# Kernel optimization log

Hardware: AMD Instinct MI355X
Metric: run time of the kernel (lower is better)

Reference implementation:

```python
"""One inference step of a hybrid decoder trunk (DEPTH layers) serving two request groups with the same weights.

Layer (pre-RMSNorm, plain residual adds):
  x = x + 1/2 * SwiGLU_1(RMSNorm(x))                      # macaron half-step FFN before mixing
  h = RMSNorm(x); z = h @ w_in                            # ONE combined input projection
  z -> [q (8x64) | k (2x64) | v (2x64) | u (512) | gv (512)] # columns partitioned among head groups
  head group A: sliding-window (128) GQA with rotary + learned per-head sinks, banded 128-query blocks
  head group B: chunked gMLP spatial gating, chunks of 128: gelu(u) * (tril(W_s) @ RMSNorm(gelu(gv)) + b)
  x = x + w_out @ concat(RMSNorm(A), RMSNorm(B))           # ONE output projection
  x = x + 1/2 * SwiGLU_2(RMSNorm(x))                      # macaron half-step FFN after mixing
Final RMSNorm after the stack.

Inputs:
  x_prompt    (BATCH, SEQ, D_MODEL)            positions 0..SEQ-1
  x_sample    (DEC_BATCH, DEC_SEQ, D_MODEL)    positions PAST_LEN..PAST_LEN+DEC_SEQ-1
  cache_k_win (DEPTH, DEC_BATCH, min(WINDOW,PAST_LEN), N_KV, HEAD_DIM)  rotated keys of the last window positions
  cache_v_win (DEPTH, DEC_BATCH, min(WINDOW,PAST_LEN), N_KV, HEAD_DIM)
  weights (leading DEPTH axis except norm_final)
Outputs (tuple):
  y_prompt          (BATCH, SEQ, D_MODEL)
  y_sample          (DEC_BATCH, DEC_SEQ, D_MODEL)
  new_k_win_prompt  (DEPTH, BATCH, min(WINDOW,SEQ), N_KV, HEAD_DIM)
  new_v_win_prompt  (DEPTH, BATCH, min(WINDOW,SEQ), N_KV, HEAD_DIM)
  new_k_win_sample  (DEPTH, DEC_BATCH, min(WINDOW,PAST_LEN), N_KV, HEAD_DIM)
  new_v_win_sample  (DEPTH, DEC_BATCH, min(WINDOW,PAST_LEN), N_KV, HEAD_DIM)
  new_gv_prompt     (DEPTH, BATCH, CHUNK, G_HEADS, G_DIM)   gMLP v rows of the prompt's last chunk
  new_gv_sample     (DEPTH, DEC_BATCH, DEC_SEQ, G_HEADS, G_DIM)  gMLP v rows of the new chunk opened at PAST_LEN
"""
import jax, jax.numpy as jnp
from jax import lax

D_MODEL = 1024
BATCH = 4
SEQ = 4096
DEPTH = 1
DEC_BATCH = 128
DEC_SEQ = 4
PAST_LEN = 16384

D_MIX = D_MODEL
D_ATTN = D_MIX // 2
D_GMLP = D_MIX - D_ATTN
HEAD_DIM = 64
N_HEADS = D_ATTN // HEAD_DIM
N_KV = 2
GQA = N_HEADS // N_KV
WINDOW = 128
ROPE_THETA = 10000.0
CHUNK = 128
G_DIM = 64
G_HEADS = D_GMLP // G_DIM
D_FF = 2816
EPS = 1e-6
Q_W = N_HEADS * HEAD_DIM
KV_W = N_KV * HEAD_DIM
D_IN = Q_W + 2 * KV_W + 2 * D_GMLP


def _rmsnorm(x, g):
    xf = x.astype(jnp.float32)
    y = xf * lax.rsqrt(jnp.mean(xf * xf, axis=-1, keepdims=True) + EPS)
    return (y * g.astype(jnp.float32)).astype(x.dtype)


def _rope(x, pos):
    inv_freq = ROPE_THETA ** (-jnp.arange(0, HEAD_DIM, 2, dtype=jnp.float32) / HEAD_DIM)
    ang = pos.astype(jnp.float32)[:, None] * inv_freq[None, :]
    c = jnp.cos(ang)[:, None, :]
    s = jnp.sin(ang)[:, None, :]
    xf = x.astype(jnp.float32)
    x1, x2 = xf[..., :HEAD_DIM // 2], xf[..., HEAD_DIM // 2:]
    return jnp.concatenate([x1 * c - x2 * s, x2 * c + x1 * s], axis=-1).astype(x.dtype)


def _ffn_half(x, g, wg, wu, wd):
    h = _rmsnorm(x, g)
    return x + 0.5 * ((jax.nn.silu(h @ wg) * (h @ wu)) @ wd)


def _in_proj(h, w_in, g_v):
    z = h @ w_in
    lead = z.shape[:-1]
    i1 = Q_W
    i2 = i1 + KV_W
    i3 = i2 + KV_W
    i4 = i3 + D_GMLP
    q = z[..., :i1].reshape(*lead, N_HEADS, HEAD_DIM)
    k = z[..., i1:i2].reshape(*lead, N_KV, HEAD_DIM)
    v = z[..., i2:i3].reshape(*lead, N_KV, HEAD_DIM)
    u = jax.nn.gelu(z[..., i3:i4])
    gv = _rmsnorm(jax.nn.gelu(z[..., i4:]), g_v).reshape(*lead, G_HEADS, G_DIM)
    return q, k, v, u, gv


def _sink_attend(q, k, v, valid, sinks):
    s = jnp.einsum('...qkgd,...skd->...kgqs', q, k).astype(jnp.float32) * (HEAD_DIM ** -0.5)
    s = jnp.where(valid, s, -jnp.inf)
    sink = jnp.broadcast_to(sinks.astype(jnp.float32).reshape(N_KV, GQA, 1, 1), s.shape[:-1] + (1,))
    p = jax.nn.softmax(jnp.concatenate([s, sink], axis=-1), axis=-1)[..., :-1]
    return jnp.einsum('...kgqs,...skd->...qkgd', p.astype(v.dtype), v)


def _swa_prompt(q, k, v, sinks):
    B, S = q.shape[:2]
    nb = S // WINDOW
    qb = q.reshape(B, nb, WINDOW, N_KV, GQA, HEAD_DIM)
    kp = jnp.pad(k, ((0, 0), (WINDOW, 0), (0, 0), (0, 0)))
    vp = jnp.pad(v, ((0, 0), (WINDOW, 0), (0, 0), (0, 0)))
    kb = jnp.concatenate([kp[:, :S].reshape(B, nb, WINDOW, N_KV, HEAD_DIM),
                          k.reshape(B, nb, WINDOW, N_KV, HEAD_DIM)], axis=2)
    vb = jnp.concatenate([vp[:, :S].reshape(B, nb, WINDOW, N_KV, HEAD_DIM),
                          v.reshape(B, nb, WINDOW, N_KV, HEAD_DIM)], axis=2)
    qi = jnp.arange(WINDOW)
    sj = jnp.arange(2 * WINDOW)
    n = jnp.arange(nb)
    dist = WINDOW + qi[:, None] - sj[None, :]
    kpos = (n[:, None] - 1) * WINDOW + sj[None, :]
    valid = ((dist >= 0) & (dist < WINDOW))[None] & (kpos >= 0)[:, None, :]
    o = _sink_attend(qb, kb, vb, valid[None, :, None, None], sinks)
    return o.reshape(B, S, Q_W)


def _swa_sample(q, k_all, v_all, kpos, qpos, sinks):
    Bd, T = q.shape[:2]
    qg = q.reshape(Bd, T, N_KV, GQA, HEAD_DIM)
    dist = qpos[:, None] - kpos[None, :]
    valid = (dist >= 0) & (dist < WINDOW)
    o = _sink_attend(qg, k_all, v_all, valid, sinks)
    return o.reshape(Bd, T, Q_W)


def _gmlp(u, gv, ws, b_s):
    B, L = u.shape[:2]
    c = min(L, CHUNK)
    vb = gv.reshape(B, L // c, c, G_HEADS, G_DIM)
    mixed = jnp.einsum('hts,bnshd->bnthd', ws[:, :c, :c], vb) + b_s[:, :c].T[None, None, :, :, None]
    return u * mixed.reshape(B, L, D_GMLP)


def _out_proj(ya, yg, g_a, g_g, w_out):
    return jnp.concatenate([_rmsnorm(ya, g_a), _rmsnorm(yg, g_g)], axis=-1) @ w_out


def setup_inputs(seed: int = 0) -> dict:
    key = jax.random.key(seed)
    ks = jax.random.split(key, 24)
    f32 = jnp.float32
    w_buf = min(WINDOW, PAST_LEN)

    def nrm(k, shape, scale):
        return jax.random.normal(k, shape, f32) * scale

    def gain(k, shape):
        return 1.0 + 0.02 * jax.random.normal(k, shape, f32)

    return {
        "x_prompt": nrm(ks[0], (BATCH, SEQ, D_MODEL), 1.0),
        "x_sample": nrm(ks[1], (DEC_BATCH, DEC_SEQ, D_MODEL), 1.0),
        "cache_k_win": nrm(ks[2], (DEPTH, DEC_BATCH, w_buf, N_KV, HEAD_DIM), 1.0),
        "cache_v_win": nrm(ks[3], (DEPTH, DEC_BATCH, w_buf, N_KV, HEAD_DIM), 1.0),
        "norm_ffn1": gain(ks[4], (DEPTH, D_MODEL)),
        "ffn1_gate": nrm(ks[5], (DEPTH, D_MODEL, D_FF), D_MODEL ** -0.5),
        "ffn1_up": nrm(ks[6], (DEPTH, D_MODEL, D_FF), D_MODEL ** -0.5),
        "ffn1_down": nrm(ks[7], (DEPTH, D_FF, D_MODEL), D_FF ** -0.5),
        "norm_mix": gain(ks[8], (DEPTH, D_MODEL)),
        "w_in": nrm(ks[9], (DEPTH, D_MODEL, D_IN), D_MODEL ** -0.5),
        "attn_sinks": nrm(ks[10], (DEPTH, N_HEADS), 0.5),
        "gmlp_v_norm": gain(ks[11], (DEPTH, D_GMLP)),
        "gmlp_w_s": nrm(ks[12], (DEPTH, G_HEADS, CHUNK, CHUNK), CHUNK ** -0.5),
        "gmlp_b_s": gain(ks[13], (DEPTH, G_HEADS, CHUNK)),
        "norm_attn_out": gain(ks[14], (DEPTH, D_ATTN)),
        "norm_gmlp_out": gain(ks[15], (DEPTH, D_GMLP)),
        "w_out": nrm(ks[16], (DEPTH, D_MIX, D_MODEL), D_MIX ** -0.5),
        "norm_ffn2": gain(ks[17], (DEPTH, D_MODEL)),
        "ffn2_gate": nrm(ks[18], (DEPTH, D_MODEL, D_FF), D_MODEL ** -0.5),
        "ffn2_up": nrm(ks[19], (DEPTH, D_MODEL, D_FF), D_MODEL ** -0.5),
        "ffn2_down": nrm(ks[20], (DEPTH, D_FF, D_MODEL), D_FF ** -0.5),
        "norm_final": gain(ks[21], (D_MODEL,)),
    }


def reference(x_prompt, x_sample, cache_k_win, cache_v_win, norm_ffn1, ffn1_gate, ffn1_up, ffn1_down,
              norm_mix, w_in, attn_sinks, gmlp_v_norm, gmlp_w_s, gmlp_b_s, norm_attn_out, norm_gmlp_out,
              w_out, norm_ffn2, ffn2_gate, ffn2_up, ffn2_down, norm_final):
    S = x_prompt.shape[1]
    T = x_sample.shape[1]
    w_buf = cache_k_win.shape[2]
    pos_p = jnp.arange(S, dtype=jnp.int32)
    pos_s = PAST_LEN + jnp.arange(T, dtype=jnp.int32)
    kpos_s = jnp.concatenate([PAST_LEN - w_buf + jnp.arange(w_buf, dtype=jnp.int32), pos_s])
    tril = jnp.tril(jnp.ones((CHUNK, CHUNK), dtype=bool))

    hp, hs = x_prompt, x_sample
    kwp, vwp, kws, vws, gvp, gvs = [], [], [], [], [], []
    for l in range(DEPTH):
        hp = _ffn_half(hp, norm_ffn1[l], ffn1_gate[l], ffn1_up[l], ffn1_down[l])
        hs = _ffn_half(hs, norm_ffn1[l], ffn1_gate[l], ffn1_up[l], ffn1_down[l])
        ws = jnp.where(tril, gmlp_w_s[l], jnp.zeros((), gmlp_w_s.dtype))

        q, k, v, u, gv = _in_proj(_rmsnorm(hp, norm_mix[l]), w_in[l], gmlp_v_norm[l])
        q = _rope(q, pos_p)
        k = _rope(k, pos_p)
        ya = _swa_prompt(q, k, v, attn_sinks[l])
        yg = _gmlp(u, gv, ws, gmlp_b_s[l])
        hp = hp + _out_proj(ya, yg, norm_attn_out[l], norm_gmlp_out[l], w_out[l])
        kwp.append(k[:, -min(WINDOW, S):])
        vwp.append(v[:, -min(WINDOW, S):])
        gvp.append(gv[:, -CHUNK:])

        q, k, v, u, gv = _in_proj(_rmsnorm(hs, norm_mix[l]), w_in[l], gmlp_v_norm[l])
        q = _rope(q, pos_s)
        k = _rope(k, pos_s)
        k_all = jnp.concatenate([cache_k_win[l].astype(k.dtype), k], axis=1)
        v_all = jnp.concatenate([cache_v_win[l].astype(v.dtype), v], axis=1)
        ya = _swa_sample(q, k_all, v_all, kpos_s, pos_s, attn_sinks[l])
        yg = _gmlp(u, gv, ws, gmlp_b_s[l])
        hs = hs + _out_proj(ya, yg, norm_attn_out[l], norm_gmlp_out[l], w_out[l])
        kws.append(k_all[:, -w_buf:])
        vws.append(v_all[:, -w_buf:])
        gvs.append(gv)

        hp = _ffn_half(hp, norm_ffn2[l], ffn2_gate[l], ffn2_up[l], ffn2_down[l])
        hs = _ffn_half(hs, norm_ffn2[l], ffn2_gate[l], ffn2_up[l], ffn2_down[l])

    y_prompt = _rmsnorm(hp, norm_final)
    y_sample = _rmsnorm(hs, norm_final)
    return (y_prompt, y_sample, jnp.stack(kwp), jnp.stack(vwp), jnp.stack(kws), jnp.stack(vws),
            jnp.stack(gvp), jnp.stack(gvs))
```

## Files before the change

kernel.hip:

```cpp
#include <hip/hip_runtime.h>
#include <cstdio>
#include <cstdint>
#include <cmath>
namespace pg8 {
#define PG8_LAS __attribute__((address_space(3)))
typedef unsigned short bf16_t;
typedef short bf16x8 __attribute__((ext_vector_type(8)));
typedef float f32x4 __attribute__((ext_vector_type(4)));
typedef unsigned u32x4 __attribute__((ext_vector_type(4)));
constexpr int BM = 256, BK = 64, HALF = 128, HTB = HALF * BK * 2  , STAGE_BYTES = 8 * HTB, NXCD = 8, WGM = 8;

__host__ __device__ __forceinline__ int lds_byte(int r, int c) { const int st = (r >> 4) * 2 + (c >> 5), rr = r & 15, cc = c & 31, ob = rr * 64 + cc * 2; return st * 1024 + (ob ^ (((ob >> 9) & 1) << 5)); }
__host__ __device__ __forceinline__ void stage_rc(int b, int& R, int& C) { const int st = b / 1024, sb = b % 1024, swz = sb ^ (((sb >> 9) & 1) << 5); R = (st >> 1) * 16 + swz / 64; C = (st & 1) * 32 + (swz % 64) / 2; }
__host__ __device__ __forceinline__ int perm32(int rho) { const int n = rho >> 4, i = rho & 15; return 8 * (i >> 2) + 4 * n + (i & 3); }

struct Unit { int pm, pn; };
struct Gemm { const bf16_t* A; const bf16_t* Bt; int M, N, K; };

struct StaticOrder {
    int nM, nN, nwg, G, c;
    __host__ __device__ void init(int M, int N, int G_, int c_) { nM = M / BM; nN = N / BM; nwg = nM * nN; G = G_; c = c_; }
    __host__ __device__ bool next(int i, Unit& u) const {
        const long L = (long)i * G + c; if (L >= nwg) return false;
        int wgid = (int)L; { const int q = nwg / NXCD, r = nwg % NXCD, xcd = wgid % NXCD, off = wgid / NXCD; wgid = (xcd < r ? xcd * (q + 1) : r * (q + 1) + (xcd - r) * q) + off; }
        const int nig = WGM * nN, gid = wgid / nig, fm = gid * WGM, gsz = (nM - fm) < WGM ? (nM - fm) : WGM;
        u.pm = fm + ((wgid % nig) % gsz); u.pn = (wgid % nig) / gsz; return true;
    }
    __device__ __forceinline__ void a_ready(const Unit&) const {}
    __device__ __forceinline__ void done(const Unit&) const {}
};

__device__ __forceinline__ unsigned cvt_pk_bf16(float lo, float hi) { unsigned r; asm volatile("v_cvt_pk_bf16_f32 %0, %1, %2" : "=v"(r) : "v"(lo), "v"(hi)); return r; }
typedef float f32x2 __attribute__((ext_vector_type(2)));
constexpr float LOG2E = 1.4426950408889634f;
constexpr float RMS_EPS = 1e-6f;
__device__ __forceinline__ float xsum4(float s) { s += __shfl_xor(s, 16); s += __shfl_xor(s, 32); return s; }
__device__ __forceinline__ float row_rscale16(const float* ss, int row, int fq) {
    const f32x4 v = *(const f32x4*)(ss + (size_t)row * 16 + 4 * fq);
    const float s = xsum4((v[0] + v[1]) + (v[2] + v[3]));
    return __builtin_amdgcn_rsqf(s * (1.0f / 1024.0f) + RMS_EPS);
}
__device__ __forceinline__ float silu_mul(float g, float u) { return g * u * __builtin_amdgcn_rcpf(1.0f + __builtin_amdgcn_exp2f(-LOG2E * g)); }
__device__ __forceinline__ float gelu_tanh(float x) {
    const float t = x * (1.0f + 0.044715f * x * x);
    return x * __builtin_amdgcn_rcpf(1.0f + __builtin_amdgcn_exp2f(-2.0f * 0.7978845608028654f * LOG2E * t));
}
__device__ __forceinline__ u32x4 pack8(const f32x4& a, const f32x4& b) { u32x4 w; w.x = cvt_pk_bf16(a[0], a[1]); w.y = cvt_pk_bf16(a[2], a[3]); w.z = cvt_pk_bf16(b[0], b[1]); w.w = cvt_pk_bf16(b[2], b[3]); return w; }

template <bool SCALED> struct EpiSwiGLU {
    static constexpr bool PERM = true, AFTER_DRAIN = false;
    bf16_t* H; int ldh; const float* ss;
    __device__ __forceinline__ void operator()(const f32x4 (&acc)[2][2][4][2], const Unit& u, int wr, int wc, int fr, int fq) const {
        const int row0 = u.pm * BM + wr * 64 + fr, col0 = u.pn * HALF + wc * 32 + 8 * fq;
#pragma unroll
        for (int ai = 0; ai < 2; ++ai)
#pragma unroll
            for (int m = 0; m < 4; ++m) { const int row = row0 + ai * HALF + m * 16;
                float rs = 1.0f; if (SCALED) rs = row_rscale16(ss, row, fq);
                f32x4 h[2];
#pragma unroll
                for (int n = 0; n < 2; ++n) { const f32x4 g = acc[ai][0][m][n] * rs, v = acc[ai][1][m][n] * rs;
#pragma unroll
                    for (int i = 0; i < 4; ++i) h[n][i] = silu_mul(g[i], v[i]); }
                *(u32x4*)(H + (size_t)row * ldh + col0) = pack8(h[0], h[1]); }
    }
};

template <bool WB> struct EpiRes {
    static constexpr bool PERM = true, AFTER_DRAIN = false;
    const float* res_p; const float* res_s;
    int split_pm; float* X; bf16_t* XB; float* ss; float scale;
    __device__ __forceinline__ float apply4(int row, int col, const f32x4& v) const {
        const size_t off = (size_t)row * 1024 + col; const f32x4 r = *(const f32x4*)(res_s + off); const f32x4 o = r + v * scale;
        *(f32x4*)(X + off) = o;
        if (WB) { typedef unsigned u32x2_ __attribute__((ext_vector_type(2))); u32x2_ w; w.x = cvt_pk_bf16(o[0], o[1]); w.y = cvt_pk_bf16(o[2], o[3]); *(u32x2_*)(XB + off) = w; }
        return (o[0] * o[0] + o[1] * o[1]) + (o[2] * o[2] + o[3] * o[3]);
    }
    __device__ __forceinline__ void operator()(const f32x4 (&acc)[2][2][4][2], const Unit& u, int wr, int wc, int fr, int fq) const {
        const int row0 = u.pm * BM + wr * 64 + fr, col0 = u.pn * BM + wc * 32 + 8 * fq;
        const float* rb = (u.pm < split_pm) ? res_p : res_s;
#pragma unroll
        for (int ai = 0; ai < 2; ++ai)
#pragma unroll
            for (int m = 0; m < 4; ++m) { const int row = row0 + ai * HALF + m * 16; const size_t off = (size_t)row * 1024 + col0; float q = 0.f;
#pragma unroll
                for (int bj = 0; bj < 2; ++bj) {
                    const f32x4 r0 = *(const f32x4*)(rb + off + bj * HALF), r1 = *(const f32x4*)(rb + off + bj * HALF + 4);
                    const f32x4 o0 = r0 + acc[ai][bj][m][0] * scale, o1 = r1 + acc[ai][bj][m][1] * scale;
                    q += (o0[0] * o0[0] + o0[1] * o0[1]) + (o0[2] * o0[2] + o0[3] * o0[3]); q += (o1[0] * o1[0] + o1[1] * o1[1]) + (o1[2] * o1[2] + o1[3] * o1[3]);
                    *(f32x4*)(X + off + bj * HALF) = o0; *(f32x4*)(X + off + bj * HALF + 4) = o1;
                    if (WB) *(u32x4*)(XB + off + bj * HALF) = pack8(o0, o1); }
                q = xsum4(q);
                if (fq == 0) ss[(size_t)row * 16 + u.pn * 4 + wc] = q; }
    }
};

struct EpiInProj {
    static constexpr bool PERM = true, AFTER_DRAIN = false;
    bf16_t* Z; const float* ss1; const float* rope; float* ssv; float* outb; long o_kp, o_ks, d_p, d_s;
    __device__ __forceinline__ void operator()(const f32x4 (&acc)[2][2][4][2], const Unit& u, int wr, int wc, int fr, int fq) const {
        const int row0 = u.pm * BM + wr * 64 + fr, pn = u.pn, cb = pn * BM + wc * 64 + 8 * fq;
        const bool rot = (pn < 2) || (pn == 2 && wc < 2);
#pragma unroll
        for (int ai = 0; ai < 2; ++ai)
#pragma unroll
            for (int m = 0; m < 4; ++m) { const int row = row0 + ai * HALF + m * 16;
                const float rs = row_rscale16(ss1, row, fq);
                f32x4 a0 = acc[ai][0][m][0] * rs, a1 = acc[ai][0][m][1] * rs, b0 = acc[ai][1][m][0] * rs, b1 = acc[ai][1][m][1] * rs;
                if (rot) {
                    const int pi = (row < 16384) ? (row & 4095) : (4096 + (row & 3));
                    const float* ct = rope + (size_t)pi * 64 + 8 * fq;
                    const f32x4 c0 = *(const f32x4*)(ct), c1 = *(const f32x4*)(ct + 4), s0 = *(const f32x4*)(ct + 32), s1 = *(const f32x4*)(ct + 36);
                    const f32x4 x0 = a0 * c0 - b0 * s0, x1 = a1 * c1 - b1 * s1, y0 = b0 * c0 + a0 * s0, y1 = b1 * c1 + a1 * s1;
                    a0 = x0; a1 = x1; b0 = y0; b1 = y1;
                    if (pn < 2) { const float qs = 0.125f * LOG2E; a0 = a0 * qs; a1 = a1 * qs; b0 = b0 * qs; b1 = b1 * qs; }
                } else if (pn >= 3) {
#pragma unroll
                    for (int i = 0; i < 4; ++i) { a0[i] = gelu_tanh(a0[i]); a1[i] = gelu_tanh(a1[i]); b0[i] = gelu_tanh(b0[i]); b1[i] = gelu_tanh(b1[i]); }
                    if (pn >= 5) {
                        float q = (a0[0] * a0[0] + a0[1] * a0[1]) + (a0[2] * a0[2] + a0[3] * a0[3]); q += (a1[0] * a1[0] + a1[1] * a1[1]) + (a1[2] * a1[2] + a1[3] * a1[3]);
                        q += (b0[0] * b0[0] + b0[1] * b0[1]) + (b0[2] * b0[2] + b0[3] * b0[3]); q += (b1[0] * b1[0] + b1[1] * b1[1]) + (b1[2] * b1[2] + b1[3] * b1[3]);
                        q = xsum4(q);
                        if (fq == 0) ssv[(size_t)row * 8 + (pn - 5) * 4 + wc] = q; }
                }
                if (pn == 2) {
                    const bool smp = (u.pm >= 64); float* ob = outb + (smp ? o_ks : o_kp) + ((wc >= 2) ? (smp ? d_s : d_p) : 0); const int kvh = wc & 1; bool wr_ = false; size_t o = 0;
                    if (u.pm >= 64) { const int bs = (row - 16384) >> 2, t = row & 3; o = ((size_t)(bs * 128 + 124 + t) * 2 + kvh) * 64 + 8 * fq; wr_ = true; }
                    else if ((u.pm & 15) == 15 && ai == 1) { const int bp = row >> 12, t = (row & 4095) - 3968; o = ((size_t)(bp * 128 + t) * 2 + kvh) * 64 + 8 * fq; wr_ = true; }
                    if (wr_) { *(f32x4*)(ob + o) = a0; *(f32x4*)(ob + o + 4) = a1; *(f32x4*)(ob + o + 32) = b0; *(f32x4*)(ob + o + 36) = b1; }
                }
                bf16_t* zr = Z + (size_t)row * 1792 + cb;
                *(u32x4*)(zr) = pack8(a0, a1); *(u32x4*)(zr + 32) = pack8(b0, b1); }
    }
};
template <class Epi, class Sched, bool ALIGN_EPI = false, bool SP2 = false>
__device__ __forceinline__ void gemm_phase(PG8_LAS unsigned char* lds, const Gemm g, const Sched& S, const Epi& E) {
    const int tid = threadIdx.x, wid = __builtin_amdgcn_readfirstlane(tid >> 6), lane = tid & 63, wr = wid >> 2, wc = wid & 3, fr = lane & 15, fq = lane >> 4;
    const int K = g.K, nt = K / BK;
    unsigned voffA[2], voffB[2];
#pragma unroll
// ... 51 lines not shown
            const char* a1 = cA + (size_t)(t + 1) * kstep;
            const char* a2 = last ? nA : cA + (size_t)(t + 2) * kstep; const char* b2 = last ? nB : cB + (size_t)(t + 2) * kstep;
            const char* a3 = a2 + kstep; const char* b3 = b2 + kstep;
            if (last && has_next) S.a_ready(nxt);
            if constexpr (SP2) {
            PG8_LDB(B0, 0, 0); PG8_LDB(B1, 0, 1); PG8_SCHED; PG8_LDA(At, 0, 0); PG8_STAGE(PG8_SA(1, 1), a1 + hstep, voffA);
            PG8_WAIT_V(8); PG8_WAIT_L(0); PG8_BAR; PG8_MMA(0, 0, At, B0); PG8_MMA(0, 1, At, B1); PG8_BAR; PG8_SCHED;
            PG8_LDA(At, 0, 1); PG8_STAGE(PG8_SB(0, 0), b2, voffB); PG8_STAGE(PG8_SB(0, 1), b2 + hstep, voffB); PG8_STAGE(PG8_SA(0, 0), a2, voffA);
            PG8_WAIT_V(8); PG8_WAIT_L(0); PG8_BAR; PG8_MMA(1, 0, At, B0); PG8_MMA(1, 1, At, B1); PG8_BAR; PG8_SCHED;
            PG8_LDB(B0, 1, 0); PG8_LDB(B1, 1, 1); PG8_SCHED; PG8_LDA(At, 1, 0); PG8_STAGE(PG8_SA(0, 1), a2 + hstep, voffA);
            PG8_WAIT_V(8); PG8_WAIT_L(0); PG8_BAR; PG8_MMA(0, 0, At, B0); PG8_MMA(0, 1, At, B1); PG8_BAR; PG8_SCHED;
            PG8_LDA(At, 1, 1); PG8_STAGE(PG8_SB(1, 0), b3, voffB); PG8_STAGE(PG8_SB(1, 1), b3 + hstep, voffB); PG8_STAGE(PG8_SA(1, 0), a3, voffA);
            PG8_WAIT_V(8); PG8_WAIT_L(0); PG8_BAR; PG8_MMA(1, 0, At, B0); PG8_MMA(1, 1, At, B1); PG8_BAR; PG8_SCHED;
            } else {
            PG8_LDB(B0, 0, 0); PG8_SCHED; PG8_LDA(At, 0, 0); PG8_STAGE(PG8_SA(1, 1), a1 + hstep, voffA);
            PG8_WAIT_L(8); PG8_BAR; PG8_WAIT_L(0); PG8_MMA(0, 0, At, B0); PG8_BAR; PG8_SCHED;
            PG8_LDB(B1, 0, 1); PG8_STAGE(PG8_SB(0, 0), b2, voffB);
            PG8_BAR; PG8_WAIT_L(0); PG8_MMA(0, 1, At, B1); PG8_BAR;
            PG8_LDA(At, 0, 1); PG8_STAGE(PG8_SA(0, 0), a2, voffA);
            PG8_BAR; PG8_WAIT_L(0); PG8_MMA(1, 0, At, B0); PG8_BAR; PG8_SCHED;
            PG8_STAGE(PG8_SB(0, 1), b2 + hstep, voffB);
            PG8_WAIT_V(6); PG8_BAR; PG8_MMA(1, 1, At, B1); PG8_BAR;
            PG8_LDB(B0, 1, 0); PG8_SCHED; PG8_LDA(At, 1, 0); PG8_STAGE(PG8_SA(0, 1), a2 + hstep, voffA);
            PG8_WAIT_L(8); PG8_BAR; PG8_WAIT_L(0); PG8_MMA(0, 0, At, B0); PG8_BAR; PG8_SCHED;
            PG8_LDB(B1, 1, 1); PG8_STAGE(PG8_SB(1, 0), b3, voffB);
            PG8_BAR; PG8_WAIT_L(0); PG8_MMA(0, 1, At, B1); PG8_BAR;
            PG8_LDA(At, 1, 1); PG8_STAGE(PG8_SA(1, 0), a3, voffA);
            PG8_BAR; PG8_WAIT_L(0); PG8_MMA(1, 0, At, B0); PG8_BAR; PG8_SCHED;
            PG8_STAGE(PG8_SB(1, 1), b3 + hstep, voffB);
            PG8_WAIT_V(6); PG8_BAR; PG8_MMA(1, 1, At, B1); PG8_BAR;
            }
        }
        if constexpr (ALIGN_EPI) { if (wr == 0) PG8_BAR; }
        if constexpr (!Epi::AFTER_DRAIN) { E(acc, cur, wr, wc, fr, fq); S.done(cur); }
        if (!has_next) break;
#pragma unroll
        for (int a = 0; a < 2; ++a)
#pragma unroll
            for (int b = 0; b < 2; ++b)
#pragma unroll
                for (int m = 0; m < 4; ++m)
#pragma unroll
                    for (int n = 0; n < 2; ++n) acc[a][b][m][n] = (f32x4){0.f, 0.f, 0.f, 0.f};
        cur = nxt; cA = nA; cB = nB; ++ui;
        if constexpr (ALIGN_EPI) { if (wr == 1) PG8_BAR; }
    }
    PG8_WAIT_V(0);
    if constexpr (!ALIGN_EPI) { if (wr == 0) PG8_BAR; }
    PG8_BAR;
    if constexpr (Epi::AFTER_DRAIN) { E.fused(acc, cur, wr, wc, fr, fq, lds, wid, lane); S.done(cur); }
#undef PG8_SA
#undef PG8_SB
#undef PG8_STAGE
#undef PG8_LDA
#undef PG8_LDB
#undef PG8_MMA
#undef PG8_WAIT_V
#undef PG8_WAIT_L
#undef PG8_BAR
#undef PG8_SCHED
}
}

#ifndef PG8_SP2
#define PG8_SP2 true
#endif
#ifndef PG8_ALIGN
#define PG8_ALIGN true
#endif
#ifndef MK_N_LAUNCHES
#define MK_N_LAUNCHES 1
#endif
constexpr int NWAVES = 8;
constexpr int N_PHASES = 9;
constexpr int N_LAUNCHES = MK_N_LAUNCHES;
constexpr int DM = 1024, FF = 2816, NGU = 2 * FF, DIN = 1792;
constexpr int MP = 16384, MS = 512, M = MP + MS;
constexpr int ZQ = 0, ZK = 512, ZV = 640, ZU = 768, ZG = 1280;
constexpr float EPS = 1e-6f, LOG2E_F = 1.4426950408889634f;
constexpr size_t O_Y = 0, O_KP = 17301504, O_VP = 17367040, O_KS = 17432576, O_VS = 19529728, O_GP = 21626880, O_GS = 21889024, O_END = 22151168;
constexpr size_t MiB = 1u << 20;
constexpr size_t WS_CTL = 0, CTL_ZERO_BYTES = 1 * MiB;
constexpr size_t WS_WGU1 = 1 * MiB, WS_WD1 = 12 * MiB, WS_WIN = 18 * MiB, WS_WOUT = 22 * MiB, WS_WGU2 = 24 * MiB, WS_WD2 = 35 * MiB;
constexpr size_t WS_TRIL = 41 * MiB, WS_ROPE = 42 * MiB, WS_SS1 = 44 * MiB, WS_SS2 = 46 * MiB, WS_SS3 = 48 * MiB, WS_SSV = 50 * MiB;
constexpr size_t WS_XB = 52 * MiB;
constexpr size_t WS_H = 86 * MiB;
constexpr size_t WS_Z = WS_H, WS_AO = WS_H + (size_t)M * DIN * 2;
constexpr size_t WS_END = WS_H + (size_t)M * FF * 2;
static_assert(WS_AO + (size_t)M * DM * 2 <= WS_END && WS_END <= 256 * MiB && WS_XB + (size_t)M * DM * 2 <= WS_H, "d_ws map");
static_assert(WS_WGU1 + (size_t)NGU * DM * 2 <= WS_WD1 && WS_WD1 + (size_t)DM * FF * 2 <= WS_WIN && WS_WIN + (size_t)DIN * DM * 2 <= WS_WOUT && WS_WGU2 + (size_t)NGU * DM * 2 <= WS_WD2 && WS_WD2 + (size_t)DM * FF * 2 <= WS_TRIL, "weights map");
static_assert(WS_ROPE + 4100 * 64 * 4 <= WS_SS1 && WS_SS1 + (size_t)M * 64 <= WS_SS2 && WS_SSV + (size_t)M * 32 <= WS_XB, "small tables map");
constexpr int CW_TMO = 0, CW_CODE = 1, CW_BAR = 4096;
constexpr int RING_OFF = 0, PHASE_BYTES = 139264;
constexpr int XCH_OFF = 135168;
constexpr int LDSCTL_OFF = PHASE_BYTES, MISC_OFF = LDSCTL_OFF + 320;
constexpr int LDS_BYTES = 147456;
// ... 149 lines not shown
    LAS float* scr = (LAS float*)(F.lds + RING_OFF + F.wave * 16384);
    const int gw = F.vcu * NWAVES + F.wave, NGW = F.G * NWAVES;
    bf16* Wgu1 = (bf16*)(F.ws + WS_WGU1); bf16* Wd1 = (bf16*)(F.ws + WS_WD1); bf16* Win = (bf16*)(F.ws + WS_WIN); bf16* Wout = (bf16*)(F.ws + WS_WOUT); bf16* Wgu2 = (bf16*)(F.ws + WS_WGU2); bf16* Wd2 = (bf16*)(F.ws + WS_WD2);
    constexpr int I_GU = (DM / 64) * (FF / 32), I_D = (FF / 64) * (DM / 32), I_IN = (DM / 64) * (DIN / 32), I_OUT = (DM / 64) * (DM / 32);
    constexpr int NITEMS = 4 * I_GU + 2 * I_D + I_IN + I_OUT;
    for (int it = gw; it < NITEMS; it += NGW) {
        int r = it;
        if (r < I_GU) { p0_transpose_item(F.in[5], DM, FF, Wgu1, 1, nullptr, scr, r, F.lane); continue; } r -= I_GU;
        if (r < I_GU) { p0_transpose_item(F.in[6], DM, FF, Wgu1, 2, nullptr, scr, r, F.lane); continue; } r -= I_GU;
        if (r < I_D) { p0_transpose_item(F.in[7], FF, DM, Wd1, 0, nullptr, scr, r, F.lane); continue; } r -= I_D;
        if (r < I_IN) { p0_transpose_item(F.in[9], DM, DIN, Win, 3, F.in[8], scr, r, F.lane); continue; } r -= I_IN;
        if (r < I_OUT) { p0_transpose_item(F.in[16], DM, DM, Wout, 0, nullptr, scr, r, F.lane); continue; } r -= I_OUT;
        if (r < I_GU) { p0_transpose_item(F.in[18], DM, FF, Wgu2, 1, F.in[17], scr, r, F.lane); continue; } r -= I_GU;
        if (r < I_GU) { p0_transpose_item(F.in[19], DM, FF, Wgu2, 2, F.in[17], scr, r, F.lane); continue; } r -= I_GU;
        p0_transpose_item(F.in[20], FF, DM, Wd2, 0, nullptr, scr, r, F.lane);
    }
    bf16* XB = (bf16*)(F.ws + WS_XB);
    for (int m = gw; m < M; m += NGW) { const float* xr = (m < MP) ? F.in[0] + (size_t)m * DM : F.in[1] + (size_t)(m - MP) * DM; rms_row_to_bf16(F.lane, xr, F.in[4], XB + (size_t)m * DM); }
    float* rope = (float*)(F.ws + WS_ROPE);
    const int gt = F.vcu * (NWAVES * 64) + F.tid, NGT = F.G * NWAVES * 64;
    for (int e = gt; e < 4100 * 32; e += NGT) { const int pi = e >> 5, i = e & 31; const int pos = pi < 4096 ? pi : 16384 + (pi - 4096);
        const float ang = (float)pos * c_inv_freq[i]; float sn, cs; sincos_d(ang, sn, cs); rope[pi * 64 + i] = cs; rope[pi * 64 + 32 + i] = sn; }
    bf16* tril = (bf16*)(F.ws + WS_TRIL);
    for (int e = gt; e < 8 * 128 * 128; e += NGT) { const int s = e & 127, t = (e >> 7) & 127; tril[e] = (bf16)f2bf(s <= t ? F.in[12][e] : 0.f); }
}

constexpr int KVS = 160;
constexpr int GVS = 1056;
typedef short v4i16_t __attribute__((ext_vector_type(4)));
__device__ __forceinline__ s16x4 vtr(LAS const unsigned char* p) { return __builtin_bit_cast(s16x4, __builtin_amdgcn_ds_read_tr16_b64_v4i16((LAS v4i16_t*)p)); }
__device__ __forceinline__ unsigned cvtpk(float lo, float hi) { unsigned r; asm volatile("v_cvt_pk_bf16_f32 %0, %1, %2" : "=v"(r) : "v"(lo), "v"(hi)); return r; }
#define MFMA16(a, b, c) __builtin_amdgcn_mfma_f32_16x16x32_bf16((a), (b), (c), 0, 0, 0)
template <int K, class Epi> __device__ __forceinline__ void mini_gemm(LAS unsigned char* lds, const bf16* A, const bf16* Bt, int rowbase, int tile, const Epi& E, int tid, int wave, int lane) {
    constexpr int KW = K / 8, NKS = KW / 32; static_assert(KW % 32 == 0, "K / 8 must be a multiple of 32");
    const int rt = tile >> 4, ct = tile & 15, g = lane >> 4, fr = lane & 15;
    const bf16* ap = A + (size_t)(rt * 32 + fr) * K + wave * KW + 8 * g;
    const bf16* bp = Bt + (size_t)(ct * 64 + fr) * K + wave * KW + 8 * g;
    f32x4 acc[2][4];
#pragma unroll
    for (int i = 0; i < 2; ++i)
#pragma unroll
        for (int c = 0; c < 4; ++c) acc[i][c] = (f32x4){0.f, 0.f, 0.f, 0.f};
#pragma unroll
    for (int ks = 0; ks < NKS; ++ks) { bf16x8 a[2], b[4];
#pragma unroll
        for (int i = 0; i < 2; ++i) a[i] = *(const GAS bf16x8*)(ap + (size_t)i * 16 * K + ks * 32);
#pragma unroll
        for (int c = 0; c < 4; ++c) b[c] = *(const GAS bf16x8*)(bp + (size_t)c * 16 * K + ks * 32);
#pragma unroll
        for (int i = 0; i < 2; ++i)
#pragma unroll
            for (int c = 0; c < 4; ++c) acc[i][c] = MFMA16(b[c], a[i], acc[i][c]); }
    LAS f32x4* P = (LAS f32x4*)lds;
#pragma unroll
    for (int i = 0; i < 2; ++i)
#pragma unroll
        for (int c = 0; c < 4; ++c) P[((wave * 2 + i) * 4 + c) * 64 + lane] = acc[i][c];
    __syncthreads();
    const int r = tid >> 4, cg = tid & 15; const int src = (((r >> 4) * 4 + (cg >> 2)) * 64) + (r & 15) + 16 * (cg & 3);
    f32x4 sum = P[src];
#pragma unroll
    for (int w = 1; w < 8; ++w) sum = sum + P[w * 512 + src];
    float q = E.apply4(rowbase + rt * 32 + r, ct * 64 + 4 * cg, sum);
    q += __shfl_xor(q, 1); q += __shfl_xor(q, 2); q += __shfl_xor(q, 4); q += __shfl_xor(q, 8);
    if (cg == 0) E.ss[(size_t)(rowbase + rt * 32 + r) * 16 + ct] = q;
    __syncthreads();
}

template <int NF> __device__ __forceinline__ void attn_core(f32x4 (&o)[4], bf16x8 qf0, bf16x8 qf1, LAS const unsigned char* kp, LAS const unsigned char* vp, int slot0, int slot_lo, int slot_hi, float sink2) {
    f32x4 s[NF];
#pragma unroll
    for (int f = 0; f < NF; ++f) { const bf16x8 k0 = *(const LAS bf16x8*)(kp + f * 16 * KVS), k1 = *(const LAS bf16x8*)(kp + f * 16 * KVS + 64);
        s[f] = MFMA16(k0, qf0, ((f32x4){0.f, 0.f, 0.f, 0.f})); s[f] = MFMA16(k1, qf1, s[f]); }
    float mx = sink2;
#pragma unroll
    for (int f = 0; f < NF; ++f)
#pragma unroll
        for (int r = 0; r < 4; ++r) { const int slot = slot0 + 16 * f + r; const float v = (slot >= slot_lo && slot <= slot_hi) ? s[f][r] : -INFINITY; s[f][r] = v; mx = fmaxf(mx, v); }
    mx = fmaxf(mx, __shfl_xor(mx, 16)); mx = fmaxf(mx, __shfl_xor(mx, 32));
    float l = 0.f;
#pragma unroll
    for (int f = 0; f < NF; ++f)
#pragma unroll
        for (int r = 0; r < 4; ++r) { const float p = __builtin_amdgcn_exp2f(s[f][r] - mx); s[f][r] = p; l += p; }
    l = xs4(l) + __builtin_amdgcn_exp2f(sink2 - mx);
// ... 183 lines not shown
        const f32x4 p0 = *(const GAS f32x4*)(ss3 + (size_t)m * 16), p1 = *(const GAS f32x4*)(ss3 + (size_t)m * 16 + 4), p2 = *(const GAS f32x4*)(ss3 + (size_t)m * 16 + 8), p3 = *(const GAS f32x4*)(ss3 + (size_t)m * 16 + 12);
        const float tot = (((p0[0] + p0[1]) + (p0[2] + p0[3])) + ((p1[0] + p1[1]) + (p1[2] + p1[3]))) + (((p2[0] + p2[1]) + (p2[2] + p2[3])) + ((p3[0] + p3[1]) + (p3[2] + p3[3])));
        const float rs = 1.0f / sqrtf(tot * (1.0f / DM) + EPS);
        GAS f32x4* xr = (GAS f32x4*)(F.out + (size_t)m * DM) + F.lane;
#pragma unroll
        for (int j = 0; j < 4; ++j) xr[64 * j] = xr[64 * j] * rs * gn[j];
    }
}

struct Args { const float* in[22]; float* out; unsigned char* ws; int ph_lo, ph_hi, li, pad; };
__global__ void __launch_bounds__(NWAVES * 64, 2) mk_fwd(Args args) {
    extern __shared__ __attribute__((aligned(16))) unsigned char lds[];
    Frame F;
    F.lds = (LAS unsigned char*)lds;
    F.MISC = (volatile LAS unsigned*)(F.lds + MISC_OFF);
    F.tid = threadIdx.x; F.lane = F.tid & 63; F.wave = __builtin_amdgcn_readfirstlane(F.tid >> 6);
    F.G = gridDim.x; { const int bx = blockIdx.x; F.vcu = (F.G % 8 == 0) ? (bx % 8) * (F.G / 8) + bx / 8 : bx; }
    unsigned char* ws = args.ws; F.ws = ws; F.out = args.out;
    F.ctl = (gu32*)(ws + WS_CTL);
#pragma unroll
    for (int i = 0; i < 22; ++i) F.in[i] = args.in[i];
    for (int u = F.tid; u < (LDS_BYTES - LDSCTL_OFF) / 4; u += NWAVES * 64) ((LAS unsigned*)(F.lds + LDSCTL_OFF))[u] = 0u;
    __syncthreads();
    XcdBarrier bar; bar.bar = (unsigned*)(F.ctl + CW_BAR); bar.x = 0; bar.st = nullptr;
    if (N_LAUNCHES == 1) bar = xcd_barrier_post((unsigned*)(F.ctl + CW_BAR), F.MISC + 8);
#define GRID_BAR() do { if (N_LAUNCHES == 1) xcd_barrier(bar); } while (0)
    const int lo = args.ph_lo, hi = args.ph_hi;
#define IN(k) (lo <= (k) && (k) < hi)
#define BOTH(k) (IN(k) && IN((k) + 1))
    bf16* XB = (bf16*)(ws + WS_XB); bf16* HB = (bf16*)(ws + WS_H); bf16* ZB = (bf16*)(ws + WS_Z); bf16* AO = (bf16*)(ws + WS_AO);
    float* SS1 = (float*)(ws + WS_SS1); float* SS2 = (float*)(ws + WS_SS2); float* SS3 = (float*)(ws + WS_SS3); float* SSV = (float*)(ws + WS_SSV);
    float* X = F.out + O_Y;

    if (IN(0)) { p0_prologue(F); if (BOTH(0)) GRID_BAR(); }
    if (IN(1)) {
        pg8::Gemm g{XB, (const bf16*)(ws + WS_WGU1), M, NGU, DM}; pg8::StaticOrder S; S.init(M, NGU, F.G, (int)blockIdx.x);
        pg8::EpiSwiGLU<false> E{HB, FF, nullptr};
        pg8::gemm_phase<pg8::EpiSwiGLU<false>, pg8::StaticOrder, PG8_ALIGN, PG8_SP2>(F.lds + RING_OFF, g, S, E);
        if (BOTH(1)) GRID_BAR();
    }
    if (IN(2)) {
        pg8::Gemm g{HB, (const bf16*)(ws + WS_WD1), MP, DM, FF}; pg8::StaticOrder S; S.init(MP, DM, F.G, (int)blockIdx.x);
        pg8::EpiRes<true> E{F.in[0], F.in[1] - (size_t)MP * DM, MP / 256, X, XB, SS1, 0.5f};
        pg8::gemm_phase<pg8::EpiRes<true>, pg8::StaticOrder, PG8_ALIGN, PG8_SP2>(F.lds + RING_OFF, g, S, E);
        for (int t = F.vcu; t < 256; t += F.G) mini_gemm<FF>(F.lds + RING_OFF, HB + (size_t)MP * FF, (const bf16*)(ws + WS_WD1), MP, t, E, F.tid, F.wave, F.lane);
        if (BOTH(2)) GRID_BAR();
    }
    if (IN(3)) {
        pg8::Gemm g{XB, (const bf16*)(ws + WS_WIN), M, DIN, DM}; pg8::StaticOrder S; S.init(M, DIN, F.G, (int)blockIdx.x);
        pg8::EpiInProj E{ZB, SS1, (const float*)(ws + WS_ROPE), SSV, F.out, (long)O_KP, (long)O_KS, (long)(O_VP - O_KP), (long)(O_VS - O_KS)};
        pg8::gemm_phase<pg8::EpiInProj, pg8::StaticOrder, PG8_ALIGN, PG8_SP2>(F.lds + RING_OFF, g, S, E);
        if (BOTH(3)) GRID_BAR();
    }
    if (IN(4)) {
        for (int u = F.vcu; u < 128; u += F.G) p4_sample_unit(F, u);
        for (int u = F.vcu; u < 256; u += F.G) p4_attn_unit(F, u >> 6, u & 63);
        for (int u = F.vcu; u < 256; u += F.G) p4_gmlp_unit(F, u >> 6, u & 63);
        if (BOTH(4)) GRID_BAR();
    }
    if (IN(5)) {
        pg8::Gemm g{AO, (const bf16*)(ws + WS_WOUT), MP, DM, DM}; pg8::StaticOrder S; S.init(MP, DM, F.G, (int)blockIdx.x);
        pg8::EpiRes<true> E{X, X, 1 << 30, X, XB, SS2, 1.0f};
        pg8::gemm_phase<pg8::EpiRes<true>, pg8::StaticOrder, PG8_ALIGN, PG8_SP2>(F.lds + RING_OFF, g, S, E);
        for (int t = F.vcu; t < 256; t += F.G) mini_gemm<DM>(F.lds + RING_OFF, AO + (size_t)MP * DM, (const bf16*)(ws + WS_WOUT), MP, t, E, F.tid, F.wave, F.lane);
        if (BOTH(5)) GRID_BAR();
    }
    if (IN(6)) {
        pg8::Gemm g{XB, (const bf16*)(ws + WS_WGU2), M, NGU, DM}; pg8::StaticOrder S; S.init(M, NGU, F.G, (int)blockIdx.x);
        pg8::EpiSwiGLU<true> E{HB, FF, SS2};
        pg8::gemm_phase<pg8::EpiSwiGLU<true>, pg8::StaticOrder, PG8_ALIGN, PG8_SP2>(F.lds + RING_OFF, g, S, E);
        if (BOTH(6)) GRID_BAR();
    }
    if (IN(7)) {
        pg8::Gemm g{HB, (const bf16*)(ws + WS_WD2), MP, DM, FF}; pg8::StaticOrder S; S.init(MP, DM, F.G, (int)blockIdx.x);
        pg8::EpiRes<false> E{X, X, 1 << 30, X, nullptr, SS3, 0.5f};
        pg8::gemm_phase<pg8::EpiRes<false>, pg8::StaticOrder, PG8_ALIGN, PG8_SP2>(F.lds + RING_OFF, g, S, E);
        for (int t = F.vcu; t < 256; t += F.G) mini_gemm<FF>(F.lds + RING_OFF, HB + (size_t)MP * FF, (const bf16*)(ws + WS_WD2), MP, t, E, F.tid, F.wave, F.lane);
        if (BOTH(7)) GRID_BAR();
    }
    if (IN(8)) p8_final(F);
#undef IN
#undef BOTH
}

extern "C" void kernel_launch(void* const* d_in, const int* in_sizes, int n_in, void* d_out, int out_size, void* d_ws, size_t ws_size, hipStream_t stream) {
    static int grid = 0;
    if (grid == 0) {
        if (n_in != 22 || in_sizes[0] != MP * DM || out_size != (int)O_END || ws_size < WS_END) { fprintf(stderr, "kernel_launch: unexpected shapes (n_in %d, in0 %d, out %d, ws %zu); nothing launched\n", n_in, n_in > 0 ? in_sizes[0] : -1, out_size, ws_size); grid = -1; return; }
        int dev = 0, cus = 0, per_cu = 0;
        if (hipGetDevice(&dev) != hipSuccess || hipDeviceGetAttribute(&cus, hipDeviceAttributeMultiprocessorCount, dev) != hipSuccess) { fprintf(stderr, "kernel_launch: device query failed\n"); grid = -1; return; }
        if (hipFuncSetAttribute((const void*)mk_fwd, hipFuncAttributeMaxDynamicSharedMemorySize, LDS_BYTES) != hipSuccess) { fprintf(stderr, "kernel_launch: hipFuncSetAttribute failed\n"); grid = -1; return; }
        if (hipOccupancyMaxActiveBlocksPerMultiprocessor(&per_cu, (const void*)mk_fwd, NWAVES * 64, LDS_BYTES) != hipSuccess || per_cu < 1) { fprintf(stderr, "kernel_launch: occupancy query reports %d workgroups per CU\n", per_cu); grid = -1; (void)hipGetLastError(); return; }
        (void)hipGetLastError();
        grid = cus;
    }
    if (grid < 0) return;
    if (hipMemsetAsync((char*)d_ws + WS_CTL, 0, CTL_ZERO_BYTES, stream) != hipSuccess) { fprintf(stderr, "kernel_launch: hipMemsetAsync failed\n"); return; }
    Args a{};
    for (int i = 0; i < 22; ++i) a.in[i] = (const float*)d_in[i];
    a.out = (float*)d_out; a.ws = (unsigned char*)d_ws;
    for (int li = 0; li < N_LAUNCHES; ++li) {
        a.ph_lo = (N_LAUNCHES == 1) ? 0 : li; a.ph_hi = (N_LAUNCHES == 1) ? N_PHASES : li + 1; a.li = li;
        hipLaunchKernelGGL(mk_fwd, dim3(grid), dim3(NWAVES * 64), LDS_BYTES, stream, a);
        const hipError_t le = hipPeekAtLastError();
        if (le != hipSuccess) { fprintf(stderr, "kernel_launch: launch %d failed: %s\n", li, hipGetErrorName(le)); break; }
    }
}
```

Measured before the change: 832.3 us.

## Carry residual stream in bf16 between phases and prefetch mini-GEMM operands

The residual epilogues stop writing the fp32 residual X in the early phases and instead read the residual back from the bf16 copy XB, so each residual pass moves half the bytes. The fp32 X is written only in the final FFN phase. Row RMS scales are hoisted ahead of the epilogue loops, and mini_gemm loads its operands in chunks before the MFMAs to overlap memory latency. Accumulating the residual through bf16 rounding between phases is a precision risk. Optional probe code repeats phases under a PROBE macro that is off by default.

Result: faster. 793.0 us (-4.7%).

```diff
diff --git a/kernel.hip b/kernel.hip
--- a/kernel.hip
+++ b/kernel.hip
@@ -52,11 +52,16 @@
     bf16_t* H; int ldh; const float* ss;
     __device__ __forceinline__ void operator()(const f32x4 (&acc)[2][2][4][2], const Unit& u, int wr, int wc, int fr, int fq) const {
         const int row0 = u.pm * BM + wr * 64 + fr, col0 = u.pn * HALF + wc * 32 + 8 * fq;
+        float rsv[2][4];
 #pragma unroll
         for (int ai = 0; ai < 2; ++ai)
 #pragma unroll
+            for (int m = 0; m < 4; ++m) rsv[ai][m] = SCALED ? row_rscale16(ss, row0 + ai * HALF + m * 16, fq) : 1.0f;
+#pragma unroll
+        for (int ai = 0; ai < 2; ++ai)
+#pragma unroll
             for (int m = 0; m < 4; ++m) { const int row = row0 + ai * HALF + m * 16;
-                float rs = 1.0f; if (SCALED) rs = row_rscale16(ss, row, fq);
+                const float rs = rsv[ai][m];
                 f32x4 h[2];
 #pragma unroll
                 for (int n = 0; n < 2; ++n) { const f32x4 g = acc[ai][0][m][n] * rs, v = acc[ai][1][m][n] * rs;
@@ -66,14 +71,18 @@
     }
 };
 
-template <bool WB> struct EpiRes {
+template <int RES, bool WX, bool WB> struct EpiRes {
     static constexpr bool PERM = true, AFTER_DRAIN = false;
     const float* res_p; const float* res_s;
     int split_pm; float* X; bf16_t* XB; float* ss; float scale;
     __device__ __forceinline__ float apply4(int row, int col, const f32x4& v) const {
-        const size_t off = (size_t)row * 1024 + col; const f32x4 r = *(const f32x4*)(res_s + off); const f32x4 o = r + v * scale;
-        *(f32x4*)(X + off) = o;
-        if (WB) { typedef unsigned u32x2_ __attribute__((ext_vector_type(2))); u32x2_ w; w.x = cvt_pk_bf16(o[0], o[1]); w.y = cvt_pk_bf16(o[2], o[3]); *(u32x2_*)(XB + off) = w; }
+        typedef unsigned u32x2_ __attribute__((ext_vector_type(2)));
+        const size_t off = (size_t)row * 1024 + col; f32x4 r;
+        if (RES == 0) r = *(const f32x4*)(res_s + off);
+        else { const u32x2_ w = *(const u32x2_*)(XB + off); r = (f32x4){__builtin_bit_cast(float, w.x << 16), __builtin_bit_cast(float, w.x & 0xffff0000u), __builtin_bit_cast(float, w.y << 16), __builtin_bit_cast(float, w.y & 0xffff0000u)}; }
+        const f32x4 o = r + v * scale;
+        if (WX) *(f32x4*)(X + off) = o;
+        if (WB) { u32x2_ w; w.x = cvt_pk_bf16(o[0], o[1]); w.y = cvt_pk_bf16(o[2], o[3]); *(u32x2_*)(XB + off) = w; }
         return (o[0] * o[0] + o[1] * o[1]) + (o[2] * o[2] + o[3] * o[3]);
     }
     __device__ __forceinline__ void operator()(const f32x4 (&acc)[2][2][4][2], const Unit& u, int wr, int wc, int fr, int fq) const {
@@ -85,10 +94,14 @@
             for (int m = 0; m < 4; ++m) { const int row = row0 + ai * HALF + m * 16; const size_t off = (size_t)row * 1024 + col0; float q = 0.f;
 #pragma unroll
                 for (int bj = 0; bj < 2; ++bj) {
-                    const f32x4 r0 = *(const f32x4*)(rb + off + bj * HALF), r1 = *(const f32x4*)(rb + off + bj * HALF + 4);
+                    f32x4 r0, r1;
+                    if (RES == 0) { r0 = *(const f32x4*)(rb + off + bj * HALF); r1 = *(const f32x4*)(rb + off + bj * HALF + 4); }
+                    else { const u32x4 w = *(const u32x4*)(XB + off + bj * HALF);
+                        r0 = (f32x4){__builtin_bit_cast(float, w.x << 16), __builtin_bit_cast(float, w.x & 0xffff0000u), __builtin_bit_cast(float, w.y << 16), __builtin_bit_cast(float, w.y & 0xffff0000u)};
+                        r1 = (f32x4){__builtin_bit_cast(float, w.z << 16), __builtin_bit_cast(float, w.z & 0xffff0000u), __builtin_bit_cast(float, w.w << 16), __builtin_bit_cast(float, w.w & 0xffff0000u)}; }
                     const f32x4 o0 = r0 + acc[ai][bj][m][0] * scale, o1 = r1 + acc[ai][bj][m][1] * scale;
                     q += (o0[0] * o0[0] + o0[1] * o0[1]) + (o0[2] * o0[2] + o0[3] * o0[3]); q += (o1[0] * o1[0] + o1[1] * o1[1]) + (o1[2] * o1[2] + o1[3] * o1[3]);
-                    *(f32x4*)(X + off + bj * HALF) = o0; *(f32x4*)(X + off + bj * HALF + 4) = o1;
+                    if (WX) { *(f32x4*)(X + off + bj * HALF) = o0; *(f32x4*)(X + off + bj * HALF + 4) = o1; }
                     if (WB) *(u32x4*)(XB + off + bj * HALF) = pack8(o0, o1); }
                 q = xsum4(q);
                 if (fq == 0) ss[(size_t)row * 16 + u.pn * 4 + wc] = q; }
@@ -101,11 +114,16 @@
     __device__ __forceinline__ void operator()(const f32x4 (&acc)[2][2][4][2], const Unit& u, int wr, int wc, int fr, int fq) const {
         const int row0 = u.pm * BM + wr * 64 + fr, pn = u.pn, cb = pn * BM + wc * 64 + 8 * fq;
         const bool rot = (pn < 2) || (pn == 2 && wc < 2);
+        float rsv[2][4];
 #pragma unroll
         for (int ai = 0; ai < 2; ++ai)
 #pragma unroll
+            for (int m = 0; m < 4; ++m) rsv[ai][m] = row_rscale16(ss1, row0 + ai * HALF + m * 16, fq);
+#pragma unroll
+        for (int ai = 0; ai < 2; ++ai)
+#pragma unroll
             for (int m = 0; m < 4; ++m) { const int row = row0 + ai * HALF + m * 16;
-                const float rs = row_rscale16(ss1, row, fq);
+                const float rs = rsv[ai][m];
                 f32x4 a0 = acc[ai][0][m][0] * rs, a1 = acc[ai][0][m][1] * rs, b0 = acc[ai][1][m][0] * rs, b1 = acc[ai][1][m][1] * rs;
                 if (rot) {
                     const int pi = (row < 16384) ? (row & 4095) : (4096 + (row & 3));
@@ -223,6 +241,9 @@
             }
         }
         if constexpr (ALIGN_EPI) { if (wr == 0) PG8_BAR; }
+#if PROBE == 4
+        if constexpr (!Epi::AFTER_DRAIN) { E(acc, cur, wr, wc, fr, fq); asm volatile("" ::: "memory"); }
+#endif
         if constexpr (!Epi::AFTER_DRAIN) { E(acc, cur, wr, wc, fr, fq); S.done(cur); }
         if (!has_next) break;
 #pragma unroll
@@ -253,6 +274,9 @@
 }
 }
 
+#ifndef PROBE
+#define PROBE 0
+#endif
 #ifndef PG8_SP2
 #define PG8_SP2 true
 #endif
@@ -468,7 +492,7 @@
 __device__ __forceinline__ unsigned cvtpk(float lo, float hi) { unsigned r; asm volatile("v_cvt_pk_bf16_f32 %0, %1, %2" : "=v"(r) : "v"(lo), "v"(hi)); return r; }
 #define MFMA16(a, b, c) __builtin_amdgcn_mfma_f32_16x16x32_bf16((a), (b), (c), 0, 0, 0)
 template <int K, class Epi> __device__ __forceinline__ void mini_gemm(LAS unsigned char* lds, const bf16* A, const bf16* Bt, int rowbase, int tile, const Epi& E, int tid, int wave, int lane) {
-    constexpr int KW = K / 8, NKS = KW / 32; static_assert(KW % 32 == 0, "K / 8 must be a multiple of 32");
+    constexpr int KW = K / 8, NKS = KW / 32, CH = 4, NCH = (NKS + CH - 1) / CH; static_assert(KW % 32 == 0 && NCH <= 3, "K / 8 must be a multiple of 32");
     const int rt = tile >> 4, ct = tile & 15, g = lane >> 4, fr = lane & 15;
     const bf16* ap = A + (size_t)(rt * 32 + fr) * K + wave * KW + 8 * g;
     const bf16* bp = Bt + (size_t)(ct * 64 + fr) * K + wave * KW + 8 * g;
@@ -477,16 +501,20 @@
     for (int i = 0; i < 2; ++i)
 #pragma unroll
         for (int c = 0; c < 4; ++c) acc[i][c] = (f32x4){0.f, 0.f, 0.f, 0.f};
-#pragma unroll
-    for (int ks = 0; ks < NKS; ++ks) { bf16x8 a[2], b[4];
-#pragma unroll
-        for (int i = 0; i < 2; ++i) a[i] = *(const GAS bf16x8*)(ap + (size_t)i * 16 * K + ks * 32);
-#pragma unroll
-        for (int c = 0; c < 4; ++c) b[c] = *(const GAS bf16x8*)(bp + (size_t)c * 16 * K + ks * 32);
-#pragma unroll
-        for (int i = 0; i < 2; ++i)
-#pragma unroll
-            for (int c = 0; c < 4; ++c) acc[i][c] = MFMA16(b[c], a[i], acc[i][c]); }
+    bf16x8 fa[3][CH][2], fb[3][CH][4];
+#define MINI_LOAD(ch) do { _Pragma("unroll") for (int k = 0; k < CH; ++k) if ((ch) * CH + k < NKS) { \
+        _Pragma("unroll") for (int i = 0; i < 2; ++i) fa[ch][k][i] = *(const GAS bf16x8*)(ap + (size_t)i * 16 * K + ((ch) * CH + k) * 32); \
+        _Pragma("unroll") for (int c = 0; c < 4; ++c) fb[ch][k][c] = *(const GAS bf16x8*)(bp + (size_t)c * 16 * K + ((ch) * CH + k) * 32); } } while (0)
+#define MINI_MMA(ch) do { _Pragma("unroll") for (int k = 0; k < CH; ++k) if ((ch) * CH + k < NKS) { \
+        _Pragma("unroll") for (int i = 0; i < 2; ++i) _Pragma("unroll") for (int c = 0; c < 4; ++c) acc[i][c] = MFMA16(fb[ch][k][c], fa[ch][k][i], acc[i][c]); } } while (0)
+    MINI_LOAD(0); if (NCH > 1) MINI_LOAD(1);
+    __builtin_amdgcn_sched_barrier(0);
+    MINI_MMA(0);
+    if (NCH > 2) { __builtin_amdgcn_sched_barrier(0); MINI_LOAD(2); __builtin_amdgcn_sched_barrier(0); }
+    if (NCH > 1) MINI_MMA(1);
+    if (NCH > 2) MINI_MMA(2);
+#undef MINI_LOAD
+#undef MINI_MMA
     LAS f32x4* P = (LAS f32x4*)lds;
 #pragma unroll
     for (int i = 0; i < 2; ++i)
@@ -736,36 +764,66 @@
     float* SS1 = (float*)(ws + WS_SS1); float* SS2 = (float*)(ws + WS_SS2); float* SS3 = (float*)(ws + WS_SS3); float* SSV = (float*)(ws + WS_SSV);
     float* X = F.out + O_Y;
 
-    if (IN(0)) { p0_prologue(F); if (BOTH(0)) GRID_BAR(); }
+    if (IN(0)) { p0_prologue(F);
+#if PROBE == 5
+        GRID_BAR(); p0_prologue(F);
+#endif
+        if (BOTH(0)) GRID_BAR(); }
     if (IN(1)) {
         pg8::Gemm g{XB, (const bf16*)(ws + WS_WGU1), M, NGU, DM}; pg8::StaticOrder S; S.init(M, NGU, F.G, (int)blockIdx.x);
         pg8::EpiSwiGLU<false> E{HB, FF, nullptr};
         pg8::gemm_phase<pg8::EpiSwiGLU<false>, pg8::StaticOrder, PG8_ALIGN, PG8_SP2>(F.lds + RING_OFF, g, S, E);
+#if PROBE == 1
+        GRID_BAR(); pg8::gemm_phase<pg8::EpiSwiGLU<false>, pg8::StaticOrder, PG8_ALIGN, PG8_SP2>(F.lds + RING_OFF, g, S, E);
+#endif
         if (BOTH(1)) GRID_BAR();
     }
     if (IN(2)) {
         pg8::Gemm g{HB, (const bf16*)(ws + WS_WD1), MP, DM, FF}; pg8::StaticOrder S; S.init(MP, DM, F.G, (int)blockIdx.x);
-        pg8::EpiRes<true> E{F.in[0], F.in[1] - (size_t)MP * DM, MP / 256, X, XB, SS1, 0.5f};
-        pg8::gemm_phase<pg8::EpiRes<true>, pg8::StaticOrder, PG8_ALIGN, PG8_SP2>(F.lds + RING_OFF, g, S, E);
+        pg8::EpiRes<0, false, true> E{F.in[0], F.in[1] - (size_t)MP * DM, MP / 256, nullptr, XB, SS1, 0.5f};
+        pg8::gemm_phase<pg8::EpiRes<0, false, true>, pg8::StaticOrder, PG8_ALIGN, PG8_SP2>(F.lds + RING_OFF, g, S, E);
         for (int t = F.vcu; t < 256; t += F.G) mini_gemm<FF>(F.lds + RING_OFF, HB + (size_t)MP * FF, (const bf16*)(ws + WS_WD1), MP, t, E, F.tid, F.wave, F.lane);
+#if PROBE == 2
+        GRID_BAR(); pg8::gemm_phase<pg8::EpiRes<0, false, true>, pg8::StaticOrder, PG8_ALIGN, PG8_SP2>(F.lds + RING_OFF, g, S, E);
+#endif
+#if PROBE == 3
+        GRID_BAR(); for (int t = F.vcu; t < 256; t += F.G) mini_gemm<FF>(F.lds + RING_OFF, HB + (size_t)MP * FF, (const bf16*)(ws + WS_WD1), MP, t, E, F.tid, F.wave, F.lane);
+#endif
         if (BOTH(2)) GRID_BAR();
     }
     if (IN(3)) {
         pg8::Gemm g{XB, (const bf16*)(ws + WS_WIN), M, DIN, DM}; pg8::StaticOrder S; S.init(M, DIN, F.G, (int)blockIdx.x);
         pg8::EpiInProj E{ZB, SS1, (const float*)(ws + WS_ROPE), SSV, F.out, (long)O_KP, (long)O_KS, (long)(O_VP - O_KP), (long)(O_VS - O_KS)};
         pg8::gemm_phase<pg8::EpiInProj, pg8::StaticOrder, PG8_ALIGN, PG8_SP2>(F.lds + RING_OFF, g, S, E);
+#if PROBE == 7
+        GRID_BAR(); pg8::gemm_phase<pg8::EpiInProj, pg8::StaticOrder, PG8_ALIGN, PG8_SP2>(F.lds + RING_OFF, g, S, E);
+#endif
         if (BOTH(3)) GRID_BAR();
     }
     if (IN(4)) {
         for (int u = F.vcu; u < 128; u += F.G) p4_sample_unit(F, u);
         for (int u = F.vcu; u < 256; u += F.G) p4_attn_unit(F, u >> 6, u & 63);
         for (int u = F.vcu; u < 256; u += F.G) p4_gmlp_unit(F, u >> 6, u & 63);
+#if PROBE == 6
+        GRID_BAR();
+        for (int u = F.vcu; u < 128; u += F.G) p4_sample_unit(F, u);
+        for (int u = F.vcu; u < 256; u += F.G) p4_attn_unit(F, u >> 6, u & 63);
+        for (int u = F.vcu; u < 256; u += F.G) p4_gmlp_unit(F, u >> 6, u & 63);
+#endif
+#if PROBE == 8
+        GRID_BAR();
+        for (int u = F.vcu; u < 256; u += F.G) p4_attn_unit(F, u >> 6, u & 63);
+#endif
+#if PROBE == 9
+        GRID_BAR();
+        for (int u = F.vcu; u < 256; u += F.G) p4_gmlp_unit(F, u >> 6, u & 63);
+#endif
         if (BOTH(4)) GRID_BAR();
     }
     if (IN(5)) {
         pg8::Gemm g{AO, (const bf16*)(ws + WS_WOUT), MP, DM, DM}; pg8::StaticOrder S; S.init(MP, DM, F.G, (int)blockIdx.x);
-        pg8::EpiRes<true> E{X, X, 1 << 30, X, XB, SS2, 1.0f};
-        pg8::gemm_phase<pg8::EpiRes<true>, pg8::StaticOrder, PG8_ALIGN, PG8_SP2>(F.lds + RING_OFF, g, S, E);
+        pg8::EpiRes<1, false, true> E{nullptr, nullptr, 1 << 30, nullptr, XB, SS2, 1.0f};
+        pg8::gemm_phase<pg8::EpiRes<1, false, true>, pg8::StaticOrder, PG8_ALIGN, PG8_SP2>(F.lds + RING_OFF, g, S, E);
         for (int t = F.vcu; t < 256; t += F.G) mini_gemm<DM>(F.lds + RING_OFF, AO + (size_t)MP * DM, (const bf16*)(ws + WS_WOUT), MP, t, E, F.tid, F.wave, F.lane);
         if (BOTH(5)) GRID_BAR();
     }
@@ -777,8 +835,8 @@
     }
     if (IN(7)) {
         pg8::Gemm g{HB, (const bf16*)(ws + WS_WD2), MP, DM, FF}; pg8::StaticOrder S; S.init(MP, DM, F.G, (int)blockIdx.x);
-        pg8::EpiRes<false> E{X, X, 1 << 30, X, nullptr, SS3, 0.5f};
-        pg8::gemm_phase<pg8::EpiRes<false>, pg8::StaticOrder, PG8_ALIGN, PG8_SP2>(F.lds + RING_OFF, g, S, E);
+        pg8::EpiRes<1, true, false> E{nullptr, nullptr, 1 << 30, X, XB, SS3, 0.5f};
+        pg8::gemm_phase<pg8::EpiRes<1, true, false>, pg8::StaticOrder, PG8_ALIGN, PG8_SP2>(F.lds + RING_OFF, g, S, E);
         for (int t = F.vcu; t < 256; t += F.G) mini_gemm<FF>(F.lds + RING_OFF, HB + (size_t)MP * FF, (const bf16*)(ws + WS_WD2), MP, t, E, F.tid, F.wave, F.lane);
         if (BOTH(7)) GRID_BAR();
     }
```
